# Performance work log

Measured on AMD Instinct MI355X. Metric: run time of the kernel, lower is better.

## Reference

```python
import math
import jax, jax.numpy as jnp
from jax import lax

D_MODEL = 1024
BATCH = 16
SEQ = 4096
DEPTH = 1

HEAD_DIM = 64
D_MIX = D_MODEL
A_HEADS = D_MIX // 2 // HEAD_DIM
A_KV = A_HEADS // 4
B_HEADS = D_MIX // 2 // HEAD_DIM
B_KV = B_HEADS // 4
D_A = A_HEADS * HEAD_DIM
D_B = B_HEADS * HEAD_DIM
KV_A = A_KV * HEAD_DIM
KV_B = B_KV * HEAD_DIM
N_HEADS_TOTAL = A_HEADS + B_HEADS
SWA_WINDOW = 128
ATTN_BLOCK = 128
CMP_LEN = 32
CMP_STRIDE = 16
CMP_HIDDEN = 256
SEL_LEN = 64
SEL_TOPK = 16
NSA_WINDOW = 512
NSA_Q_CHUNK = 32
N_NSA_BRANCHES = 3
N_BUCKETS = 32
MAX_DISTANCE = 128
FORCE_BONUS = 1e4
EPS = 1e-6
PROJ_SIZES = (D_A, KV_A, KV_A, D_A,
              D_B, KV_B, KV_B, KV_B, KV_B, KV_B, KV_B, D_B, B_HEADS * N_NSA_BRANCHES)
D_PROJ = sum(PROJ_SIZES)


def _split_points():
    pts, acc = [], 0
    for s in PROJ_SIZES[:-1]:
        acc += s
        pts.append(acc)
    return pts


def rms_norm(x, gain):
    xf = x.astype(jnp.float32)
    y = xf * lax.rsqrt(jnp.mean(xf * xf, -1, keepdims=True) + EPS)
    return (y * gain.astype(jnp.float32)).astype(x.dtype)


def qk_norm(t, gain):
    tf = t.astype(jnp.float32)
    return tf * lax.rsqrt(jnp.mean(tf * tf, -1, keepdims=True) + EPS) * gain.astype(jnp.float32)


def t5_bucket(dist):
    n = jnp.maximum(dist, 0)
    max_exact = N_BUCKETS // 2
    nf = jnp.maximum(n, 1).astype(jnp.float32)
    large = max_exact + (jnp.log(nf / max_exact) / math.log(MAX_DISTANCE / max_exact)
                         * (N_BUCKETS - max_exact)).astype(jnp.int32)
    large = jnp.minimum(large, N_BUCKETS - 1)
    return jnp.where(n < max_exact, n, large)


def masked_softmax(logits, mask, sink=None):
    z = jnp.where(mask, logits, -jnp.inf)
    m = jnp.max(z, -1, keepdims=True)
    if sink is not None:
        m = jnp.maximum(m, sink)
    m = jnp.where(jnp.isfinite(m), m, 0.0)
    e = jnp.where(mask, jnp.exp(z - m), 0.0)
    denom = jnp.sum(e, -1, keepdims=True)
    if sink is not None:
        denom = denom + jnp.exp(sink - m)
    return e / jnp.maximum(denom, 1e-30)


def banded_gqa(q, k, v, window, head_bias, sinks):
    Bn, S, H, D = q.shape
    G = k.shape[2]
    R = H // G
    nblk = S // ATTN_BLOCK
    span = window + ATTN_BLOCK
    kp = jnp.pad(k.astype(jnp.float32), ((0, 0), (window, 0), (0, 0), (0, 0)))
    vp = jnp.pad(v.astype(jnp.float32), ((0, 0), (window, 0), (0, 0), (0, 0)))
    qb = q.reshape(Bn, nblk, ATTN_BLOCK, G, R, D).transpose(1, 0, 2, 3, 4, 5)
    hb = head_bias.astype(jnp.float32)
    sink = None if sinks is None else sinks.astype(jnp.float32).reshape(G, R, 1, 1)
    q_off = jnp.arange(ATTN_BLOCK)
    k_off = jnp.arange(span)

    def block(args):
        qi, i = args
        start = i * ATTN_BLOCK
        kb = lax.dynamic_slice_in_dim(kp, start, span, axis=1)
        vb = lax.dynamic_slice_in_dim(vp, start, span, axis=1)
        t = start + q_off
        s = start - window + k_off
        dist = t[:, None] - s[None, :]
        mask = (dist >= 0) & (dist < window) & (s[None, :] >= 0)
        bias = hb[t5_bucket(dist)].reshape(ATTN_BLOCK, span, G, R).transpose(2, 3, 0, 1)
        logits = jnp.einsum('btgrd,bsgd->bgrts', qi, kb) + bias
        p = masked_softmax(logits, mask, sink)
        return jnp.einsum('bgrts,bsgd->btgrd', p, vb)

    out = lax.map(block, (qb, jnp.arange(nblk)))
    return out.transpose(1, 0, 2, 3, 4, 5).reshape(Bn, S, H, D)


def compress_blocks(t, pos, w1, w2):
    Bn, S, G, D = t.shape
    nc = (S - CMP_LEN) // CMP_STRIDE + 1
    idx = jnp.arange(nc)[:, None] * CMP_STRIDE + jnp.arange(CMP_LEN)[None, :]
    blocks = t[:, idx] + pos[None, None, :, None, :]
    flat = blocks.transpose(0, 1, 3, 2, 4).reshape(Bn, nc, G, CMP_LEN * D)
    return jax.nn.silu(flat @ w1) @ w2


def nsa_cmp_sel(q, k_cmp, v_cmp, k_sel, v_sel, head_bias):
    Bn, S, H, D = q.shape
    G = k_sel.shape[2]
    R = H // G
    nc = k_cmp.shape[1]
    ns = S // SEL_LEN
    topk = min(SEL_TOPK, ns)
    qc_len = NSA_Q_CHUNK
    nch = S // qc_len
    kc = k_cmp.astype(jnp.float32)
    vc = v_cmp.astype(jnp.float32)
    ks_b = k_sel.astype(jnp.float32).reshape(Bn, ns, SEL_LEN, G, D).transpose(0, 3, 1, 2, 4)
    vs_b = v_sel.astype(jnp.float32).reshape(Bn, ns, SEL_LEN, G, D).transpose(0, 3, 1, 2, 4)
    c_lo = jnp.arange(nc) * CMP_STRIDE
    c_end = c_lo + CMP_LEN - 1
    s_lo = jnp.arange(ns) * SEL_LEN
    overlap = jnp.clip(jnp.minimum(c_lo[:, None] + CMP_LEN, s_lo[None, :] + SEL_LEN)
                       - jnp.maximum(c_lo[:, None], s_lo[None, :]), 0, None).astype(jnp.float32) / CMP_LEN
    tbl = head_bias.astype(jnp.float32).reshape(N_BUCKETS, G, R).transpose(1, 0, 2)
    g_idx = jnp.arange(G)[None, :, None, None]
    blk = jnp.arange(ns)
    gather = jax.vmap(jax.vmap(lambda kb, ix: kb[ix]))
    qch = q.reshape(Bn, nch, qc_len, G, R, D).transpose(1, 0, 2, 3, 4, 5)

    def chunk(args):
        qi, i = args
        t = i * qc_len + jnp.arange(qc_len)
        logits_c = jnp.einsum('btgrd,bngd->bgrtn', qi, kc)
        p_c = masked_softmax(logits_c, c_end[None, :] <= t[:, None])
        o_cmp = jnp.einsum('bgrtn,bngd->btgrd', p_c, vc)
        imp = jnp.einsum('bgrtn,nj->bgtj', p_c, overlap)
        cur = t // SEL_LEN
        valid = blk[None, :] <= cur[:, None]
        forced = (blk[None, :] == 0) | (blk[None, :] == cur[:, None]) | (blk[None, :] == cur[:, None] - 1)
        score = jnp.where(valid, imp + jnp.where(forced, FORCE_BONUS, 0.0), -jnp.inf)
        _, sel = lax.top_k(score, topk)
        kg = gather(ks_b, sel).reshape(Bn, G, qc_len, topk * SEL_LEN, D)
        vg = gather(vs_b, sel).reshape(Bn, G, qc_len, topk * SEL_LEN, D)
        spos = (sel[..., None] * SEL_LEN + jnp.arange(SEL_LEN)).reshape(Bn, G, qc_len, topk * SEL_LEN)
        dist = t[None, None, :, None] - spos
        bias = tbl[g_idx, t5_bucket(dist)].transpose(0, 1, 4, 2, 3)
        logits_s = jnp.einsum('btgrd,bgtld->bgrtl', qi, kg) + bias
        p_s = masked_softmax(logits_s, (dist >= 0)[:, :, None])
        o_sel = jnp.einsum('bgrtl,bgtld->btgrd', p_s, vg)
        return o_cmp, o_sel

    o_cmp, o_sel = lax.map(chunk, (qch, jnp.arange(nch)))
    o_cmp = o_cmp.transpose(1, 0, 2, 3, 4, 5).reshape(Bn, S, H, D)
    o_sel = o_sel.transpose(1, 0, 2, 3, 4, 5).reshape(Bn, S, H, D)
    return o_cmp, o_sel


def hybrid_layer(x, c, w_ada, b_ada, norm_gain, w_in, b_nsa_gate, q_gain_a, k_gain_a, sinks,
                 q_gain_b, k_gain_cmp, k_gain_sel, k_gain_win, cmp_pos_k, cmp_pos_v,
                 w_cmp_k1, w_cmp_k2, w_cmp_v1, w_cmp_v2, w_out, rel_bias):
    Bn, S, _ = x.shape
    qscale = HEAD_DIM ** -0.5
    mod = jax.nn.silu(c) @ w_ada + b_ada
    shift, scale, gate = jnp.split(mod, 3, axis=-1)
    h = rms_norm(x, norm_gain) * (1 + scale[:, None, :]) + shift[:, None, :]
    proj = h @ w_in
    (q_a, k_a, v_a, z_a, q_b, kc, vc, ks, vs, kw, vw, z_b, g_b) = jnp.split(proj, _split_points(), axis=-1)
    heads = lambda t, n: t.reshape(Bn, S, n, HEAD_DIM)

    qa = qk_norm(heads(q_a, A_HEADS), q_gain_a) * qscale
    ka = qk_norm(heads(k_a, A_KV), k_gain_a)
    o_a = banded_gqa(qa, ka, heads(v_a, A_KV), SWA_WINDOW, rel_bias[:, :A_HEADS], sinks)

    bias_b = rel_bias[:, A_HEADS:]
    qb = qk_norm(heads(q_b, B_HEADS), q_gain_b) * qscale
    k_cmp = qk_norm(compress_blocks(heads(kc, B_KV), cmp_pos_k, w_cmp_k1, w_cmp_k2), k_gain_cmp)
    v_cmp = compress_blocks(heads(vc, B_KV), cmp_pos_v, w_cmp_v1, w_cmp_v2)
    k_sel = qk_norm(heads(ks, B_KV), k_gain_sel)
    k_win = qk_norm(heads(kw, B_KV), k_gain_win)
    o_cmp, o_sel = nsa_cmp_sel(qb, k_cmp, v_cmp, k_sel, heads(vs, B_KV), bias_b)
    o_win = banded_gqa(qb, k_win, heads(vw, B_KV), NSA_WINDOW, bias_b, None)
    gb = jax.nn.sigmoid((g_b + b_nsa_gate).astype(jnp.float32)).reshape(Bn, S, B_HEADS, N_NSA_BRANCHES, 1)
    o_b = gb[..., 0, :] * o_cmp + gb[..., 1, :] * o_sel + gb[..., 2, :] * o_win

    y = jnp.concatenate([o_a.reshape(Bn, S, D_A) * jax.nn.silu(z_a.astype(jnp.float32)),
                         o_b.reshape(Bn, S, D_B) * jax.nn.silu(z_b.astype(jnp.float32))], axis=-1)
    out = y.astype(x.dtype) @ w_out
    return x + gate[:, None, :] * out


def setup_inputs(seed: int = 0) -> dict:
    key = jax.random.key(seed)
    ks = jax.random.split(key, 24)
    nrm = lambda k, shape, s: jax.random.normal(k, shape, jnp.float32) * s
    gain = lambda k, shape: 1.0 + 0.1 * jax.random.normal(k, shape, jnp.float32)
    L = DEPTH
    return {
        "x": nrm(ks[0], (BATCH, SEQ, D_MODEL), 1.0),
        "c": nrm(ks[1], (BATCH, D_MODEL), 1.0),
        "w_ada": nrm(ks[2], (L, D_MODEL, 3 * D_MODEL), 0.5 * D_MODEL ** -0.5),
        "b_ada": nrm(ks[3], (L, 3 * D_MODEL), 0.01),
        "norm_gain": gain(ks[4], (L, D_MODEL)),
        "w_in": nrm(ks[5], (L, D_MODEL, D_PROJ), D_MODEL ** -0.5),
        "b_nsa_gate": nrm(ks[6], (L, B_HEADS * N_NSA_BRANCHES), 0.1),
        "q_gain_a": gain(ks[7], (L, HEAD_DIM)),
        "k_gain_a": gain(ks[8], (L, HEAD_DIM)),
        "sinks": nrm(ks[9], (L, A_HEADS), 1.0),
        "q_gain_b": gain(ks[10], (L, HEAD_DIM)),
        "k_gain_cmp": gain(ks[11], (L, HEAD_DIM)),
        "k_gain_sel": gain(ks[12], (L, HEAD_DIM)),
        "k_gain_win": gain(ks[13], (L, HEAD_DIM)),
        "cmp_pos_k": nrm(ks[14], (L, CMP_LEN, HEAD_DIM), 0.5),
        "cmp_pos_v": nrm(ks[15], (L, CMP_LEN, HEAD_DIM), 0.5),
        "w_cmp_k1": nrm(ks[16], (L, CMP_LEN * HEAD_DIM, CMP_HIDDEN), (CMP_LEN * HEAD_DIM) ** -0.5),
        "w_cmp_k2": nrm(ks[17], (L, CMP_HIDDEN, HEAD_DIM), CMP_HIDDEN ** -0.5),
        "w_cmp_v1": nrm(ks[18], (L, CMP_LEN * HEAD_DIM, CMP_HIDDEN), (CMP_LEN * HEAD_DIM) ** -0.5),
        "w_cmp_v2": nrm(ks[19], (L, CMP_HIDDEN, HEAD_DIM), CMP_HIDDEN ** -0.5),
        "w_out": nrm(ks[20], (L, D_MIX, D_MODEL), D_MIX ** -0.5),
        "rel_bias": nrm(ks[21], (N_BUCKETS, N_HEADS_TOTAL), 0.5),
    }


def reference(x, c, w_ada, b_ada, norm_gain, w_in, b_nsa_gate, q_gain_a, k_gain_a, sinks,
              q_gain_b, k_gain_cmp, k_gain_sel, k_gain_win, cmp_pos_k, cmp_pos_v,
              w_cmp_k1, w_cmp_k2, w_cmp_v1, w_cmp_v2, w_out, rel_bias):
    for l in range(DEPTH):
        x = hybrid_layer(x, c, w_ada[l], b_ada[l], norm_gain[l], w_in[l], b_nsa_gate[l],
                         q_gain_a[l], k_gain_a[l], sinks[l], q_gain_b[l], k_gain_cmp[l],
                         k_gain_sel[l], k_gain_win[l], cmp_pos_k[l], cmp_pos_v[l],
                         w_cmp_k1[l], w_cmp_k2[l], w_cmp_v1[l], w_cmp_v2[l], w_out[l], rel_bias)
    return x
```

## Files before the change

### kernel.hip

```cpp
#include <hip/hip_runtime.h>
#include <cstdio>
#include <cstdint>

#ifndef GEMM_ALIGN
#define GEMM_ALIGN true
#endif
#ifndef GEMM_SP2
#define GEMM_SP2 true
#endif
#ifndef N_LAUNCHES
#define N_LAUNCHES 1
#endif

#define DI __device__ __forceinline__
#define LAS __attribute__((address_space(3)))
typedef unsigned short bf16_t;
typedef short bf16x8 __attribute__((ext_vector_type(8)));
typedef short s16x4 __attribute__((ext_vector_type(4)));
typedef float f32x2 __attribute__((ext_vector_type(2)));
typedef float f32x4 __attribute__((ext_vector_type(4)));
typedef float f32x16 __attribute__((ext_vector_type(16)));
typedef unsigned u32x2 __attribute__((ext_vector_type(2)));
typedef unsigned u32x4 __attribute__((ext_vector_type(4)));
typedef __bf16 bf16x2v __attribute__((ext_vector_type(2)));

constexpr int NBATCH = 16, SEQ = 4096, M = NBATCH * SEQ, DM = 1024, NPROJ = 3096, NPADW = 3072;
constexpr float EPS = 1e-6f, LOG2E = 1.4426950408889634f;
constexpr size_t MiB = 1u << 20;
constexpr size_t WS_CTL = 0;
constexpr size_t CTL_BYTES = 32768;
constexpr size_t WS_MOD = 1 * MiB;
constexpr size_t WS_BIAS1 = WS_MOD + 256 * 1024;
constexpr size_t WS_TBL = WS_MOD + 512 * 1024;
constexpr size_t WS_W2T = 2 * MiB;
constexpr size_t WS_W1T = 3 * MiB;
constexpr size_t WS_WOUTT = 5 * MiB;
constexpr size_t WS_WINT = 7 * MiB;
constexpr size_t WS_KCMP = 14 * MiB;
constexpr size_t WS_VCMP = 15 * MiB;
constexpr size_t WS_GB = 16 * MiB;
constexpr size_t WS_H = 32 * MiB;
constexpr size_t WS_Y = 160 * MiB;
constexpr size_t WS_HM = 288 * MiB;
constexpr size_t WS_END = WS_HM + (size_t)48 * M * 64 * 2;
constexpr int LDS_BYTES = 148992;
constexpr int LDS_MISC = 148480;
constexpr int NTHREADS = 512;

struct Params {
    const float *x, *c, *w_ada, *b_ada, *norm_gain, *w_in, *b_gate, *q_gain_a, *k_gain_a, *sinks, *q_gain_b,
        *k_gain_cmp, *k_gain_sel, *k_gain_win, *cmp_pos_k, *cmp_pos_v, *w_cmp_k1, *w_cmp_k2, *w_cmp_v1, *w_cmp_v2, *w_out, *rel_bias;
    float* out; unsigned char* ws; int ph_lo, ph_hi;
};

DI unsigned pk2(float lo, float hi) { f32x2 v = {lo, hi}; bf16x2v b = __builtin_convertvector(v, bf16x2v); return __builtin_bit_cast(unsigned, b); }
DI float bflo(unsigned u) { return __builtin_bit_cast(float, u << 16); }
DI float bfhi(unsigned u) { return __builtin_bit_cast(float, u & 0xffff0000u); }
DI float ex2(float x) { return __builtin_amdgcn_exp2f(x); }
DI float rsq(float x) { return __builtin_amdgcn_rsqf(x); }
DI float sigm(float x) { return __builtin_amdgcn_rcpf(1.f + __builtin_amdgcn_exp2f(x * -LOG2E)); }
DI float wave_sum(float v) {
#pragma unroll
    for (int o = 1; o < 64; o <<= 1) v += __shfl_xor(v, o);
    return v;
}
DI f32x4 mfma16(bf16x8 a, bf16x8 b, f32x4 c) { return __builtin_amdgcn_mfma_f32_16x16x32_bf16(a, b, c, 0, 0, 0); }
DI f32x16 mfma32(bf16x8 a, bf16x8 b, f32x16 c) { return __builtin_amdgcn_mfma_f32_32x32x16_bf16(a, b, c, 0, 0, 0); }
DI int t5_bucket(int n) {
    if (n < 16) return n < 0 ? 0 : n;
    int b = 16;
    b += (n >= 19); b += (n >= 21); b += (n >= 24); b += (n >= 27); b += (n >= 31); b += (n >= 35); b += (n >= 40); b += (n >= 46);
    b += (n >= 52); b += (n >= 59); b += (n >= 67); b += (n >= 77); b += (n >= 87); b += (n >= 99); b += (n >= 113);
    return b;
}

#define XB_TMO      128
#define XB_XCNT(j)  (256  + 64 * (j))
#define XB_XSUB(j)  (1280 + 64 * (j))
#define XB_XGEN(j)  (2304 + 64 * (j))
#define XB_TOP      3328
#define XB_TOPGEN   3392
#define XCD_BAR_WORDS 3456
#define XB_SPIN_CAP (1u << 18)
DI unsigned xb_ld(unsigned* p)              { return __hip_atomic_load(p, __ATOMIC_RELAXED, __HIP_MEMORY_SCOPE_AGENT); }
DI unsigned xb_add(unsigned* p, unsigned v) { return __hip_atomic_fetch_add(p, v, __ATOMIC_RELAXED, __HIP_MEMORY_SCOPE_AGENT); }
DI unsigned xb_xcc_id() { return (unsigned)__builtin_amdgcn_s_getreg((3 << 11) | 20) & 0xFu; }
#define XB_SPIN(cond, bar) do { unsigned _sp = 0; while (cond) { __builtin_amdgcn_s_sleep(1); \
    if ((++_sp & 255u) == 0u) { if (xb_ld(&(bar)[XB_TMO])) break; if (_sp > XB_SPIN_CAP) { atomicAdd(&(bar)[XB_TMO], 1u); break; } } } } while (0)
struct XcdBarrier { unsigned* bar; unsigned x; volatile LAS unsigned* st; };
DI XcdBarrier xcd_barrier_post(unsigned* bar, volatile LAS unsigned* st) {
    XcdBarrier b; b.bar = bar; b.x = xb_xcc_id(); b.st = st;
    if (threadIdx.x == 0) (void)xb_add(&bar[XB_XCNT(b.x)], 1u);
    return b;
}
DI void xcd_barrier_complete(unsigned* bar, unsigned x, unsigned& nloc, unsigned& nx) {
    const unsigned G = gridDim.x * gridDim.y * gridDim.z;
    unsigned sum, cnt, mine, sp = 0u;
    for (;;) {
        sum = 0u; cnt = 0u; mine = 0u;
#pragma unroll
        for (unsigned j = 0; j < 16; ++j) { const unsigned c = xb_ld(&bar[XB_XCNT(j)]); sum += c; cnt += (c > 0u) ? 1u : 0u; mine = (j == x) ? c : mine; }
        if (sum == G) break;
        __builtin_amdgcn_s_sleep(1);
        if ((++sp & 255u) == 0u) { if (xb_ld(&bar[XB_TMO])) break; if (sp > XB_SPIN_CAP) { atomicAdd(&bar[XB_TMO], 1u); break; } }
    }
    nloc = mine > 0u ? mine : 1u; nx = cnt > 0u ? cnt : 1u;
}
DI void xcd_barrier(const XcdBarrier& b) {
    asm volatile("s_waitcnt vmcnt(0)" ::: "memory");
    __syncthreads();
    if (threadIdx.x == 0) {
        unsigned* bar = b.bar;
        __builtin_amdgcn_s_waitcnt(0);
        unsigned nloc = b.st[0], nx = b.st[1];
        if (nloc == 0u) { xcd_barrier_complete(bar, b.x, nloc, nx); b.st[0] = nloc; b.st[1] = nx; }
// ... 169 lines not shown
        else if (slot < 28) { gain = q_gain_b; extra = 0.125f * LOG2E; kind = 1; }
        else if (slot < 32) kind = 0;
        else if (slot < 34) { gain = k_gain_sel; kind = 1; }
        else if (slot < 36) kind = 0;
        else if (slot < 38) { gain = k_gain_win; kind = 1; }
        else if (slot < 40) kind = 0;
        else kind = 2;
        if (kind == 1) {
            f32x4 gv[2][2];
#pragma unroll
            for (int bj = 0; bj < 2; ++bj)
#pragma unroll
                for (int n = 0; n < 2; ++n) gv[bj][n] = *(const f32x4*)(gain + 32 * bj + 8 * fq + 4 * n);
#pragma unroll
            for (int ai = 0; ai < 2; ++ai)
#pragma unroll
                for (int m = 0; m < 4; ++m) {
                    float ss = 0.f;
#pragma unroll
                    for (int bj = 0; bj < 2; ++bj)
#pragma unroll
                        for (int n = 0; n < 2; ++n) { const f32x4 a = acc[ai][bj][m][n]; ss += (a.x * a.x + a.y * a.y) + (a.z * a.z + a.w * a.w); }
                    ss += __shfl_xor(ss, 16); ss += __shfl_xor(ss, 32);
                    const float rs = rsq(ss * (1.f / 64.f) + EPS) * extra;
#pragma unroll
                    for (int bj = 0; bj < 2; ++bj) { const f32x4 v0 = acc[ai][bj][m][0] * rs * gv[bj][0], v1 = acc[ai][bj][m][1] * rs * gv[bj][1];
                        u32x4 w; w.x = pk2(v0.x, v0.y); w.y = pk2(v0.z, v0.w); w.z = pk2(v1.x, v1.y); w.w = pk2(v1.z, v1.w);
                        *(u32x4*)(base + (size_t)(ai * 128 + m * 16) * 64 + 32 * bj) = w; }
                }
        } else {
#pragma unroll
            for (int ai = 0; ai < 2; ++ai)
#pragma unroll
                for (int m = 0; m < 4; ++m)
#pragma unroll
                    for (int bj = 0; bj < 2; ++bj) { f32x4 v0 = acc[ai][bj][m][0], v1 = acc[ai][bj][m][1];
                        if (kind == 2) { v0.x *= sigm(v0.x); v0.y *= sigm(v0.y); v0.z *= sigm(v0.z); v0.w *= sigm(v0.w);
                                         v1.x *= sigm(v1.x); v1.y *= sigm(v1.y); v1.z *= sigm(v1.z); v1.w *= sigm(v1.w); }
                        u32x4 w; w.x = pk2(v0.x, v0.y); w.y = pk2(v0.z, v0.w); w.z = pk2(v1.x, v1.y); w.w = pk2(v1.z, v1.w);
                        *(u32x4*)(base + (size_t)(ai * 128 + m * 16) * 64 + 32 * bj) = w; }
        }
    }
};
struct EpiOut {
    static constexpr int BHALF = 128;
    __host__ __device__ static int brow(int R) { return R; }
    const float* x; const float* mod; float* out;
    DI void operator()(const f32x4 (&acc)[2][2][4][2], const pg8::Unit& u, int wr, int wc, int fr, int fq) const {
        const int row0 = u.pm * 256 + wr * 64 + fr, col0 = u.pn * 256 + wc * 32 + 4 * fq;
        const float* gate = mod + (u.pm >> 4) * 3072 + 2048 + col0;
        f32x4 gv[2][2];
#pragma unroll
        for (int bj = 0; bj < 2; ++bj)
#pragma unroll
            for (int n = 0; n < 2; ++n) gv[bj][n] = *(const f32x4*)(gate + bj * 128 + n * 16);
        f32x4 xa[2][2][2], xb[2][2][2];
#define EO_OFF(q, mm) ((size_t)(row0 + ((q) >> 1) * 128 + (((q) & 1) * 2 + (mm)) * 16) * 1024 + col0)
#define EO_LOAD(XV, q) do { _Pragma("unroll") for (int mm = 0; mm < 2; ++mm) _Pragma("unroll") for (int bj = 0; bj < 2; ++bj) _Pragma("unroll") for (int n = 0; n < 2; ++n) \
            XV[mm][bj][n] = *(const f32x4*)(x + EO_OFF(q, mm) + bj * 128 + n * 16); } while (0)
#define EO_STORE(XV, q) do { _Pragma("unroll") for (int mm = 0; mm < 2; ++mm) _Pragma("unroll") for (int bj = 0; bj < 2; ++bj) _Pragma("unroll") for (int n = 0; n < 2; ++n) \
            *(f32x4*)(out + EO_OFF(q, mm) + bj * 128 + n * 16) = XV[mm][bj][n] + gv[bj][n] * acc[(q) >> 1][bj][((q) & 1) * 2 + mm][n]; } while (0)
        __builtin_amdgcn_s_waitcnt(0x0F70);
        EO_LOAD(xa, 0);
        __builtin_amdgcn_sched_barrier(0);
        EO_LOAD(xb, 1);
        __builtin_amdgcn_sched_barrier(0);
        EO_STORE(xa, 0);
        __builtin_amdgcn_sched_barrier(0);
        EO_LOAD(xa, 2);
        __builtin_amdgcn_sched_barrier(0);
        EO_STORE(xb, 1);
        __builtin_amdgcn_sched_barrier(0);
        EO_LOAD(xb, 3);
        __builtin_amdgcn_sched_barrier(0);
        EO_STORE(xa, 2);
        EO_STORE(xb, 3);
        asm volatile("" ::: "memory");
#undef EO_OFF
#undef EO_LOAD
#undef EO_STORE
    }
};

DI void p0_mod_a(const Params& p, char* lds, int ht) {
    float* sc = (float*)lds;
    for (int i = ht; i < 16384; i += 256) { const int b = i >> 10, k = i & 1023; const float cv = p.c[i]; sc[k * 16 + b] = cv * sigm(cv); }
}
DI void p0_mod_b(const Params& p, int item, char* lds, int ht) {
    const int col = ht & 15, kg = ht >> 4, n0 = item * 16;
    const float* sc = (const float*)lds; float* red = (float*)(lds + 65536);
    float acc[16];
#pragma unroll
    for (int b = 0; b < 16; ++b) acc[b] = 0.f;
#pragma unroll 1
    for (int c = 0; c < 4; ++c) {
        float wv[16];
#pragma unroll
        for (int kk = 0; kk < 16; ++kk) wv[kk] = p.w_ada[(size_t)(kg * 64 + c * 16 + kk) * 3072 + n0 + col];
#pragma unroll 4
        for (int kk = 0; kk < 16; ++kk) {
            const int k = kg * 64 + c * 16 + kk;
            const float w = wv[kk];
            const f32x4* s4 = (const f32x4*)(sc + k * 16);
#pragma unroll
            for (int q = 0; q < 4; ++q) { const f32x4 s = s4[q]; acc[4 * q] += s.x * w; acc[4 * q + 1] += s.y * w; acc[4 * q + 2] += s.z * w; acc[4 * q + 3] += s.w * w; }
        }
    }
#pragma unroll
    for (int b = 0; b < 16; ++b) { float a = acc[b]; a += __shfl_xor(a, 16); a += __shfl_xor(a, 32); if ((ht & 63) < 16) red[((ht >> 6) * 16 + b) * 16 + col] = a; }
}
DI void p0_mod_c(const Params& p, int item, char* lds, int ht, float* mod) {
    const int col = ht & 15, b = ht >> 4, n0 = item * 16; const float* red = (const float*)(lds + 65536);
    const float s = (red[(0 * 16 + b) * 16 + col] + red[(1 * 16 + b) * 16 + col]) + (red[(2 * 16 + b) * 16 + col] + red[(3 * 16 + b) * 16 + col]);
    mod[b * 3072 + n0 + col] = s + p.b_ada[n0 + col];
}
DI void p0_tr_a(const float* src, int N, int kb, int nb, char* lds, int ht) {
    float* t = (float*)lds; const int k0 = kb * 64, n0 = nb * 64;
#pragma unroll 4
    for (int i = 0; i < 16; ++i) { const int r = i * 4 + (ht >> 6), cc = ht & 63;
        t[r * 65 + cc] = (n0 + cc < N) ? src[(size_t)(k0 + r) * N + n0 + cc] : 0.f; }
}
DI void p0_tr_b(bf16_t* dst, int K, int kb, int nb, char* lds, int ht) {
    const float* t = (const float*)lds; const int k0 = kb * 64, n0 = nb * 64, n = ht >> 2, kc = (ht & 3) * 16;
    u32x4 o0, o1;
    o0.x = pk2(t[(kc + 0) * 65 + n], t[(kc + 1) * 65 + n]); o0.y = pk2(t[(kc + 2) * 65 + n], t[(kc + 3) * 65 + n]);
    o0.z = pk2(t[(kc + 4) * 65 + n], t[(kc + 5) * 65 + n]); o0.w = pk2(t[(kc + 6) * 65 + n], t[(kc + 7) * 65 + n]);
    o1.x = pk2(t[(kc + 8) * 65 + n], t[(kc + 9) * 65 + n]); o1.y = pk2(t[(kc + 10) * 65 + n], t[(kc + 11) * 65 + n]);
    o1.z = pk2(t[(kc + 12) * 65 + n], t[(kc + 13) * 65 + n]); o1.w = pk2(t[(kc + 14) * 65 + n], t[(kc + 15) * 65 + n]);
    u32x4* d = (u32x4*)(dst + (size_t)(n0 + n) * K + k0 + kc); d[0] = o0; d[1] = o1;
}
DI void p0_b1_a(const Params& p, int item, char* lds, int ht) {
    const int kv = item >> 2, n0 = (item & 3) * 64, col = ht & 63, kg = ht >> 6;
    const float* pos = kv ? p.cmp_pos_v : p.cmp_pos_k; const float* w1 = kv ? p.w_cmp_v1 : p.w_cmp_k1;
    float a = 0.f;
#pragma unroll 8
    for (int kk = 0; kk < 512; ++kk) { const int k = kg * 512 + kk; a += pos[k] * w1[(size_t)k * 256 + n0 + col]; }
    ((float*)lds)[kg * 64 + col] = a;
}
DI void p0_b1_b(int item, char* lds, int ht, float* bias1) {
    const float* red = (const float*)lds; const int kv = item >> 2, n0 = (item & 3) * 64;
    if (ht < 64) bias1[kv * 256 + n0 + ht] = (red[ht] + red[64 + ht]) + (red[128 + ht] + red[192 + ht]);
}
DI void p0_tbl(const Params& p, int kind, int ht, float* T) {
    const float* gq = kind == 0 ? p.q_gain_a : p.q_gain_b; const float* gk = kind == 0 ? p.k_gain_a : (kind == 1 ? p.k_gain_sel : p.k_gain_win);
    const int head0 = kind == 0 ? 0 : 8;
    float gm = 0.f;
    for (int d = 0; d < 64; ++d) gm = fmaxf(gm, fabsf(gq[d] * gk[d]));
    for (int idx = ht; idx < 8 * 464; idx += 256) { const int r = idx / 464, rem = idx - r * 464, cp = rem / 232, i = rem - cp * 232;
        int dist = 191 - i - cp; dist = dist < 0 ? 0 : (dist > 128 ? 128 : dist);
        float bm = 0.f;
        for (int bk = 0; bk < 32; ++bk) bm = fmaxf(bm, p.rel_bias[bk * 16 + head0 + r]);
        const float shift = 8.f * gm + bm;
        T[(kind * 8 + r) * 464 + rem] = (p.rel_bias[t5_bucket(dist) * 16 + head0 + r] - shift) * LOG2E;
        if (rem == 0) T[3 * 8 * 464 + kind * 8 + r] = shift; }
    if (ht == 0) T[3 * 8 * 464 + 25 + kind] = -8.f * gm * LOG2E;
    if (kind == 0 && ht == 0) { float gc = 0.f; for (int d = 0; d < 64; ++d) gc = fmaxf(gc, fabsf(p.q_gain_b[d] * p.k_gain_cmp[d])); T[3 * 8 * 464 + 24] = -8.f * gc * LOG2E; }
}
DI void phase0(const Params& p, char* lds0) {
    float* mod = (float*)(p.ws + WS_MOD); float* bias1 = (float*)(p.ws + WS_BIAS1);
    bf16_t* WinT = (bf16_t*)(p.ws + WS_WINT); bf16_t* WoutT = (bf16_t*)(p.ws + WS_WOUTT);
    bf16_t* W1T = (bf16_t*)(p.ws + WS_W1T); bf16_t* W2T = (bf16_t*)(p.ws + WS_W2T);
    constexpr int I_MOD = 192, I_TBL = 3, I_B1 = 8, I_WIN = 16 * 48, I_WOUT = 16 * 16, I_W1 = 32 * 4, I_W2 = 4;
    constexpr int NITEMS = I_MOD + I_TBL + I_B1 + I_WIN + I_WOUT + 2 * I_W1 + 2 * I_W2;
    const int half = threadIdx.x >> 8, ht = threadIdx.x & 255;
    char* lds = lds0 + half * 73728;
    for (int it = blockIdx.x; 2 * it < NITEMS; it += gridDim.x) {
        const int item = 2 * it + half; const bool valid = item < NITEMS;
        int r = item, type = -1, a = 0;
        const float* src = nullptr; bf16_t* dst = nullptr; int K = 0, N = 0, kb = 0, nb = 0;
        if (valid) {
            if (r < I_MOD) { type = 0; a = r; }
            else if ((r -= I_MOD) < I_TBL) { type = 3; a = r; }
            else if ((r -= I_TBL) < I_B1) { type = 1; a = r; }
            else if ((r -= I_B1) < I_WIN) { type = 2; src = p.w_in; dst = WinT; K = 1024; N = NPROJ; kb = r / 48; nb = r % 48; }
            else if ((r -= I_WIN) < I_WOUT) { type = 2; src = p.w_out; dst = WoutT; K = 1024; N = 1024; kb = r / 16; nb = r % 16; }
            else if ((r -= I_WOUT) < I_W1) { type = 2; src = p.w_cmp_k1; dst = W1T; K = 2048; N = 256; kb = r / 4; nb = r % 4; }
            else if ((r -= I_W1) < I_W1) { type = 2; src = p.w_cmp_v1; dst = W1T + 256 * 2048; K = 2048; N = 256; kb = r / 4; nb = r % 4; }
            else if ((r -= I_W1) < I_W2) { type = 2; src = p.w_cmp_k2; dst = W2T; K = 256; N = 64; kb = r; nb = 0; }
            else { r -= I_W2; type = 2; src = p.w_cmp_v2; dst = W2T + 64 * 256; K = 256; N = 64; kb = r; nb = 0; }
        }
        if (type == 0) p0_mod_a(p, lds, ht); else if (type == 3) p0_tbl(p, a, ht, (float*)(p.ws + WS_TBL));
        __syncthreads();
        if (type == 0) p0_mod_b(p, a, lds, ht); else if (type == 1) p0_b1_a(p, a, lds, ht); else if (type == 2) p0_tr_a(src, N, kb, nb, lds, ht);
        __syncthreads();
        if (type == 0) p0_mod_c(p, a, lds, ht, mod); else if (type == 1) p0_b1_b(a, lds, ht, bias1); else if (type == 2) p0_tr_b(dst, K, kb, nb, lds, ht);
        __syncthreads();
    }
}

constexpr int L1_AB = 0, L1_WG = 8192, L1_WGS = 2064  , L1_WGROWS = 25  , L1_SS = L1_WG + L1_WGROWS * L1_WGS,
              L1_ACCS = 36  , L1_ACCB = 2 * 128 * L1_ACCS * 4, L1_ACC = L1_SS + 2 * 1024, L1_VB = L1_ACC + 2 * L1_ACCB, L1_END = L1_VB + 128;
static_assert(L1_END <= 147456 && L1_SS % 16 == 0 && L1_ACC % 16 == 0, "P1 LDS map");
DI void phase1(const Params& p, char* lds) {
    bf16_t* H = (bf16_t*)(p.ws + WS_H); float* GB = (float*)(p.ws + WS_GB); const float* mod = (const float*)(p.ws + WS_MOD);
    float* AB = (float*)(lds + L1_AB); float* VB = (float*)(lds + L1_VB);
    for (int rt = blockIdx.x; rt < M / 256; rt += gridDim.x) {
        int tid_ = threadIdx.x; asm volatile("" : "+v"(tid_));
        const int tid = tid_, lane = tid & 63, w = tid >> 6, tok = lane & 15, kq = lane >> 4;
        const int b = rt >> 4;
        const float* shift = mod + b * 3072; const float* scale = shift + 1024;
        __syncthreads();
        for (int k = tid; k < 1024; k += NTHREADS) { AB[k] = p.norm_gain[k] * (1.f + scale[k]); AB[1024 + k] = shift[k]; }
        __syncthreads();
        { const int c = tid & 31, kc = tid >> 5; float av = 0.f;
#pragma unroll 8
          for (int it = 0; it < 64; ++it) { const int k = kc + 16 * it; const float wr = c < 24 ? p.w_in[(size_t)k * NPROJ + 3072 + c] : 0.f;
              av += AB[1024 + k] * wr;
              if (c < L1_WGROWS) *(bf16_t*)(lds + L1_WG + c * L1_WGS + k * 2) = (bf16_t)(pk2(wr * AB[k], 0.f) & 0xffffu); }
          ((float*)(lds + L1_ACC))[kc * 32 + c] = av; }
        __syncthreads();
        if (tid < 32) { float a = 0.f; for (int kc = 0; kc < 16; ++kc) a += ((const float*)(lds + L1_ACC))[kc * 32 + tid]; VB[tid] = a + (tid < 24 ? p.b_gate[tid] : 0.f); }
        __syncthreads();
        const float* xb = p.x + ((size_t)rt * 256 + tok) * 1024 + 128 * w + 8 * kq;
        const char* wgA = lds + L1_WG + tok * L1_WGS + (128 * w + 8 * kq) * 2;
        const char* wgB = lds + L1_WG + (tok < 8 ? 16 + tok : 24) * L1_WGS + (128 * w + 8 * kq) * 2;
        f32x4 xsa[2][4][2], xsb[2][4][2];
#pragma unroll
        for (int r = 0; r < 2; ++r)
#pragma unroll
            for (int s = 0; s < 4; ++s) { xsa[r][s][0] = *(const f32x4*)(xb + r * 16 * 1024 + 32 * s); xsa[r][s][1] = *(const f32x4*)(xb + r * 16 * 1024 + 32 * s + 4); }
        auto step = [&](f32x4 (&xv)[2][4][2], f32x4 (&xl)[2][4][2], const int g) {
            if (g + 1 < 8) { const float* xg = xb + (size_t)(g + 1) * 32 * 1024;
#pragma unroll
                for (int r = 0; r < 2; ++r)
#pragma unroll
                    for (int s = 0; s < 4; ++s) { xl[r][s][0] = *(const f32x4*)(xg + r * 16 * 1024 + 32 * s); xl[r][s][1] = *(const f32x4*)(xg + r * 16 * 1024 + 32 * s + 4); } }
            float* SS = (float*)(lds + L1_SS + (g & 1) * 1024); float* ACC = (float*)(lds + L1_ACC + (g & 1) * L1_ACCB);
            float ss[2] = {0.f, 0.f}; f32x4 a0[2], a1[2];
#pragma unroll
            for (int r = 0; r < 2; ++r) { a0[r] = (f32x4){0.f, 0.f, 0.f, 0.f}; a1[r] = (f32x4){0.f, 0.f, 0.f, 0.f}; }
#pragma unroll
            for (int s = 0; s < 4; ++s) {
                const bf16x8 wf0 = *(const bf16x8*)(wgA + 64 * s), wf1 = *(const bf16x8*)(wgB + 64 * s);
#pragma unroll
                for (int r = 0; r < 2; ++r) {
                    const f32x4 u = xv[r][s][0], v = xv[r][s][1];
                    ss[r] += (u.x * u.x + u.y * u.y) + (u.z * u.z + u.w * u.w) + (v.x * v.x + v.y * v.y) + (v.z * v.z + v.w * v.w);
                    u32x4 pb; pb.x = pk2(u.x, u.y); pb.y = pk2(u.z, u.w); pb.z = pk2(v.x, v.y); pb.w = pk2(v.z, v.w);
                    const bf16x8 xf = __builtin_bit_cast(bf16x8, pb);
                    a0[r] = mfma16(wf0, xf, a0[r]); a1[r] = mfma16(wf1, xf, a1[r]);
                }
            }
#pragma unroll
            for (int r = 0; r < 2; ++r) {
                float t = ss[r]; t += __shfl_xor(t, 16); t += __shfl_xor(t, 32);
                if (kq == 0) SS[r * 128 + w * 16 + tok] = t;
                float* ar = ACC + (r * 128 + w * 16 + tok) * L1_ACCS + 4 * kq;
                *(f32x4*)ar = a0[r]; *(f32x4*)(ar + 16) = a1[r];
            }
            __syncthreads();
            float rstd[2];
#pragma unroll
            for (int r = 0; r < 2; ++r) { float t = 0.f;
#pragma unroll
                for (int ww = 0; ww < 8; ++ww) t += SS[r * 128 + ww * 16 + tok];
                rstd[r] = rsq(t * (1.f / 1024.f) + EPS); }
            bf16_t* hrow = H + ((size_t)rt * 256 + g * 32 + tok) * 1024 + 128 * w + 8 * kq;
#pragma unroll
            for (int s = 0; s < 4; ++s) { const int k = 128 * w + 32 * s + 8 * kq;
                const f32x4 g0 = *(const f32x4*)(AB + k), g1 = *(const f32x4*)(AB + k + 4), s0 = *(const f32x4*)(AB + 1024 + k), s1 = *(const f32x4*)(AB + 1024 + k + 4);
#pragma unroll
                for (int r = 0; r < 2; ++r) {
                    const f32x4 h0 = xv[r][s][0] * rstd[r] * g0 + s0, h1 = xv[r][s][1] * rstd[r] * g1 + s1;
                    u32x4 o; o.x = pk2(h0.x, h0.y); o.y = pk2(h0.z, h0.w); o.z = pk2(h1.x, h1.y); o.w = pk2(h1.z, h1.w);
                    *(u32x4*)(hrow + r * 16 * 1024 + 32 * s) = o; } }
            { const int t32 = tid >> 4, cp = tid & 15;
              const float* SSr = SS + (t32 >> 4) * 128 + (t32 & 15); const float* ACr = ACC + ((t32 >> 4) * 128 + (t32 & 15)) * L1_ACCS + cp;
              float t = 0.f, v0 = 0.f, v1 = 0.f;
#pragma unroll
              for (int ww = 0; ww < 8; ++ww) { t += SSr[ww * 16]; v0 += ACr[ww * 16 * L1_ACCS]; v1 += ACr[ww * 16 * L1_ACCS + 16]; }
              const float rs = rsq(t * (1.f / 1024.f) + EPS);
              float* gp = GB + ((size_t)rt * 256 + g * 32 + t32) * 24 + cp;
              gp[0] = sigm(rs * v0 + VB[cp]);
              if (cp < 8) gp[16] = sigm(rs * v1 + VB[16 + cp]); }
        };
#pragma unroll 1
        for (int g = 0; g < 8; g += 2) { step(xsa, xsb, g); step(xsb, xsa, g + 1); }
    }
}

DI void p3_pair(const Params& p, int it, char* lds, int tid) {
    const int lane = tid & 63, wv = tid >> 6, half = wv >> 2, w = wv & 3, ht = tid & 255;
    const int kv = it & 1, combo = 2 * (it >> 1) + half, ct = combo & 7, bg = combo >> 3, b = bg >> 1, g = bg & 1;
    const bf16_t* HM = (const bf16_t*)(p.ws + WS_HM);
    const int slot = (kv ? 30 : 28) + g;
// ... 469 lines not shown
```

Baseline: 1.356 ms.

## Split adaLN modulation GEMV over K-quarters with partial sums reduced in phase1

Restructures the phase-0 adaLN conditioning GEMV. Each work item now covers a quarter of K and 64 output columns, using float4 weight loads and register-blocked accumulation, and writes partial sums to a new workspace buffer. Phase 1 then adds the four partials plus the bias when it builds the shift and scale vectors, and one tile per batch writes the gate vector. The positional-bias GEMV is also split into more, smaller items with register-prefetched weights. The aim is to shorten the serial phase-0 critical path, at the cost of an extra reduction and extra global reads in phase 1.

```diff
diff --git a/kernel.hip b/kernel.hip
--- a/kernel.hip
+++ b/kernel.hip
@@ -31,6 +31,7 @@
 constexpr size_t CTL_BYTES = 32768;
 constexpr size_t WS_MOD = 1 * MiB;
 constexpr size_t WS_BIAS1 = WS_MOD + 256 * 1024;
+constexpr size_t WS_MODP = 24 * MiB;
 constexpr size_t WS_TBL = WS_MOD + 512 * 1024;
 constexpr size_t WS_W2T = 2 * MiB;
 constexpr size_t WS_W1T = 3 * MiB;
@@ -366,37 +367,50 @@
     }
 };
 
-DI void p0_mod_a(const Params& p, char* lds, int ht) {
+DI void p0_mod_a(const Params& p, int item, char* lds, int ht) {
     float* sc = (float*)lds;
-    for (int i = ht; i < 16384; i += 256) { const int b = i >> 10, k = i & 1023; const float cv = p.c[i]; sc[k * 16 + b] = cv * sigm(cv); }
+    const int k0 = (item / 48) * 256;
+    float cv[16];
+#pragma unroll
+    for (int j = 0; j < 16; ++j) { const int i = ht + 256 * j; cv[j] = p.c[(i >> 8) * 1024 + k0 + (i & 255)]; }
+#pragma unroll
+    for (int j = 0; j < 16; ++j) { const int i = ht + 256 * j; sc[(i & 255) * 16 + (i >> 8)] = cv[j] * sigm(cv[j]); }
 }
 DI void p0_mod_b(const Params& p, int item, char* lds, int ht) {
-    const int col = ht & 15, kg = ht >> 4, n0 = item * 16;
-    const float* sc = (const float*)lds; float* red = (float*)(lds + 65536);
-    float acc[16];
-#pragma unroll
-    for (int b = 0; b < 16; ++b) acc[b] = 0.f;
+    const int cgi = ht & 15, kg = ht >> 4, lane = ht & 63, n0 = (item % 48) * 64, k0 = (item / 48) * 256;
+    const float* sc = (const float*)lds; float* red = (float*)(lds + 16384);
+    f32x4 acc[16];
+#pragma unroll
+    for (int b = 0; b < 16; ++b) acc[b] = (f32x4){0.f, 0.f, 0.f, 0.f};
+    f32x4 wa[8], wb[8];
+#pragma unroll
+    for (int kk = 0; kk < 8; ++kk) wa[kk] = *(const f32x4*)(p.w_ada + (size_t)(k0 + kg * 16 + kk) * 3072 + n0 + 4 * cgi);
+#pragma unroll
+    for (int kk = 0; kk < 8; ++kk) wb[kk] = *(const f32x4*)(p.w_ada + (size_t)(k0 + kg * 16 + 8 + kk) * 3072 + n0 + 4 * cgi);
 #pragma unroll 1
-    for (int c = 0; c < 4; ++c) {
-        float wv[16];
-#pragma unroll
-        for (int kk = 0; kk < 16; ++kk) wv[kk] = p.w_ada[(size_t)(kg * 64 + c * 16 + kk) * 3072 + n0 + col];
-#pragma unroll 4
-        for (int kk = 0; kk < 16; ++kk) {
-            const int k = kg * 64 + c * 16 + kk;
-            const float w = wv[kk];
-            const f32x4* s4 = (const f32x4*)(sc + k * 16);
-#pragma unroll
-            for (int q = 0; q < 4; ++q) { const f32x4 s = s4[q]; acc[4 * q] += s.x * w; acc[4 * q + 1] += s.y * w; acc[4 * q + 2] += s.z * w; acc[4 * q + 3] += s.w * w; }
-        }
-    }
-#pragma unroll
-    for (int b = 0; b < 16; ++b) { float a = acc[b]; a += __shfl_xor(a, 16); a += __shfl_xor(a, 32); if ((ht & 63) < 16) red[((ht >> 6) * 16 + b) * 16 + col] = a; }
-}
-DI void p0_mod_c(const Params& p, int item, char* lds, int ht, float* mod) {
-    const int col = ht & 15, b = ht >> 4, n0 = item * 16; const float* red = (const float*)(lds + 65536);
-    const float s = (red[(0 * 16 + b) * 16 + col] + red[(1 * 16 + b) * 16 + col]) + (red[(2 * 16 + b) * 16 + col] + red[(3 * 16 + b) * 16 + col]);
-    mod[b * 3072 + n0 + col] = s + p.b_ada[n0 + col];
+    for (int c = 0; c < 2; ++c) {
+#pragma unroll
+        for (int kk = 0; kk < 8; ++kk) {
+            const f32x4* s4 = (const f32x4*)(sc + (kg * 16 + c * 8 + kk) * 16);
+            const f32x4 w = wa[kk];
+#pragma unroll
+            for (int q = 0; q < 4; ++q) { const f32x4 sv = s4[q]; acc[4 * q] += w * sv.x; acc[4 * q + 1] += w * sv.y; acc[4 * q + 2] += w * sv.z; acc[4 * q + 3] += w * sv.w; }
+        }
+#pragma unroll
+        for (int kk = 0; kk < 8; ++kk) wa[kk] = wb[kk];
+    }
+    const int r = (ht >> 6) * 2 + ((lane >> 4) & 1);
+#pragma unroll
+    for (int b = 0; b < 16; ++b) { f32x4 a = acc[b];
+        a.x += __shfl_xor(a.x, 32); a.y += __shfl_xor(a.y, 32); a.z += __shfl_xor(a.z, 32); a.w += __shfl_xor(a.w, 32);
+        if (lane < 32) *(f32x4*)(red + (r * 16 + b) * 64 + 4 * cgi) = a; }
+}
+DI void p0_mod_c(const Params& p, int item, char* lds, int ht) {
+    const int cgi = ht & 15, b = ht >> 4, n0 = (item % 48) * 64, kq = item / 48; const float* red = (const float*)(lds + 16384);
+    f32x4 sacc = {0.f, 0.f, 0.f, 0.f};
+#pragma unroll
+    for (int r = 0; r < 8; ++r) sacc += *(const f32x4*)(red + (r * 16 + b) * 64 + 4 * cgi);
+    *(f32x4*)((float*)(p.ws + WS_MODP) + ((size_t)kq * 16 + b) * 3072 + n0 + 4 * cgi) = sacc;
 }
 DI void p0_tr_a(const float* src, int N, int kb, int nb, char* lds, int ht) {
     float* t = (float*)lds; const int k0 = kb * 64, n0 = nb * 64;
@@ -414,16 +428,25 @@
     u32x4* d = (u32x4*)(dst + (size_t)(n0 + n) * K + k0 + kc); d[0] = o0; d[1] = o1;
 }
 DI void p0_b1_a(const Params& p, int item, char* lds, int ht) {
-    const int kv = item >> 2, n0 = (item & 3) * 64, col = ht & 63, kg = ht >> 6;
+    const int kv = item >> 4, n0 = (item & 15) * 16, col = ht & 15, kg = ht >> 4;
     const float* pos = kv ? p.cmp_pos_v : p.cmp_pos_k; const float* w1 = kv ? p.w_cmp_v1 : p.w_cmp_k1;
     float a = 0.f;
-#pragma unroll 8
-    for (int kk = 0; kk < 512; ++kk) { const int k = kg * 512 + kk; a += pos[k] * w1[(size_t)k * 256 + n0 + col]; }
-    ((float*)lds)[kg * 64 + col] = a;
+#pragma unroll 1
+    for (int c = 0; c < 4; ++c) {
+        float wv[32];
+#pragma unroll
+        for (int kk = 0; kk < 32; ++kk) wv[kk] = w1[(size_t)(kg * 128 + c * 32 + kk) * 256 + n0 + col];
+#pragma unroll
+        for (int kk = 0; kk < 32; ++kk) a += pos[kg * 128 + c * 32 + kk] * wv[kk];
+    }
+    ((float*)lds)[kg * 16 + col] = a;
 }
 DI void p0_b1_b(int item, char* lds, int ht, float* bias1) {
-    const float* red = (const float*)lds; const int kv = item >> 2, n0 = (item & 3) * 64;
-    if (ht < 64) bias1[kv * 256 + n0 + ht] = (red[ht] + red[64 + ht]) + (red[128 + ht] + red[192 + ht]);
+    const float* red = (const float*)lds; const int kv = item >> 4, n0 = (item & 15) * 16;
+    if (ht < 16) { float a = 0.f;
+#pragma unroll
+        for (int kg = 0; kg < 16; ++kg) a += red[kg * 16 + ht];
+        bias1[kv * 256 + n0 + ht] = a; }
 }
 DI void p0_tbl(const Params& p, int kind, int ht, float* T) {
     const float* gq = kind == 0 ? p.q_gain_a : p.q_gain_b; const float* gk = kind == 0 ? p.k_gain_a : (kind == 1 ? p.k_gain_sel : p.k_gain_win);
@@ -441,10 +464,10 @@
     if (kind == 0 && ht == 0) { float gc = 0.f; for (int d = 0; d < 64; ++d) gc = fmaxf(gc, fabsf(p.q_gain_b[d] * p.k_gain_cmp[d])); T[3 * 8 * 464 + 24] = -8.f * gc * LOG2E; }
 }
 DI void phase0(const Params& p, char* lds0) {
-    float* mod = (float*)(p.ws + WS_MOD); float* bias1 = (float*)(p.ws + WS_BIAS1);
+    float* bias1 = (float*)(p.ws + WS_BIAS1);
     bf16_t* WinT = (bf16_t*)(p.ws + WS_WINT); bf16_t* WoutT = (bf16_t*)(p.ws + WS_WOUTT);
     bf16_t* W1T = (bf16_t*)(p.ws + WS_W1T); bf16_t* W2T = (bf16_t*)(p.ws + WS_W2T);
-    constexpr int I_MOD = 192, I_TBL = 3, I_B1 = 8, I_WIN = 16 * 48, I_WOUT = 16 * 16, I_W1 = 32 * 4, I_W2 = 4;
+    constexpr int I_MOD = 192, I_TBL = 3, I_B1 = 32, I_WIN = 16 * 48, I_WOUT = 16 * 16, I_W1 = 32 * 4, I_W2 = 4;
     constexpr int NITEMS = I_MOD + I_TBL + I_B1 + I_WIN + I_WOUT + 2 * I_W1 + 2 * I_W2;
     const int half = threadIdx.x >> 8, ht = threadIdx.x & 255;
     char* lds = lds0 + half * 73728;
@@ -463,11 +486,11 @@
             else if ((r -= I_W1) < I_W2) { type = 2; src = p.w_cmp_k2; dst = W2T; K = 256; N = 64; kb = r; nb = 0; }
             else { r -= I_W2; type = 2; src = p.w_cmp_v2; dst = W2T + 64 * 256; K = 256; N = 64; kb = r; nb = 0; }
         }
-        if (type == 0) p0_mod_a(p, lds, ht); else if (type == 3) p0_tbl(p, a, ht, (float*)(p.ws + WS_TBL));
+        if (type == 0) p0_mod_a(p, a, lds, ht); else if (type == 3) p0_tbl(p, a, ht, (float*)(p.ws + WS_TBL));
         __syncthreads();
         if (type == 0) p0_mod_b(p, a, lds, ht); else if (type == 1) p0_b1_a(p, a, lds, ht); else if (type == 2) p0_tr_a(src, N, kb, nb, lds, ht);
         __syncthreads();
-        if (type == 0) p0_mod_c(p, a, lds, ht, mod); else if (type == 1) p0_b1_b(a, lds, ht, bias1); else if (type == 2) p0_tr_b(dst, K, kb, nb, lds, ht);
+        if (type == 0) p0_mod_c(p, a, lds, ht); else if (type == 1) p0_b1_b(a, lds, ht, bias1); else if (type == 2) p0_tr_b(dst, K, kb, nb, lds, ht);
         __syncthreads();
     }
 }
@@ -476,15 +499,24 @@
               L1_ACCS = 36  , L1_ACCB = 2 * 128 * L1_ACCS * 4, L1_ACC = L1_SS + 2 * 1024, L1_VB = L1_ACC + 2 * L1_ACCB, L1_END = L1_VB + 128;
 static_assert(L1_END <= 147456 && L1_SS % 16 == 0 && L1_ACC % 16 == 0, "P1 LDS map");
 DI void phase1(const Params& p, char* lds) {
-    bf16_t* H = (bf16_t*)(p.ws + WS_H); float* GB = (float*)(p.ws + WS_GB); const float* mod = (const float*)(p.ws + WS_MOD);
+    bf16_t* H = (bf16_t*)(p.ws + WS_H); float* GB = (float*)(p.ws + WS_GB); float* mod = (float*)(p.ws + WS_MOD);
     float* AB = (float*)(lds + L1_AB); float* VB = (float*)(lds + L1_VB);
     for (int rt = blockIdx.x; rt < M / 256; rt += gridDim.x) {
         int tid_ = threadIdx.x; asm volatile("" : "+v"(tid_));
         const int tid = tid_, lane = tid & 63, w = tid >> 6, tok = lane & 15, kq = lane >> 4;
         const int b = rt >> 4;
-        const float* shift = mod + b * 3072; const float* scale = shift + 1024;
-        __syncthreads();
-        for (int k = tid; k < 1024; k += NTHREADS) { AB[k] = p.norm_gain[k] * (1.f + scale[k]); AB[1024 + k] = shift[k]; }
+        const float* mp = (const float*)(p.ws + WS_MODP) + b * 3072;
+        __syncthreads();
+        for (int k = tid; k < 1024; k += NTHREADS) {
+            float sh = p.b_ada[k], sl = p.b_ada[1024 + k];
+#pragma unroll
+            for (int q = 0; q < 4; ++q) { sh += mp[(size_t)q * 16 * 3072 + k]; sl += mp[(size_t)q * 16 * 3072 + 1024 + k]; }
+            AB[k] = p.norm_gain[k] * (1.f + sl); AB[1024 + k] = sh; }
+        if ((rt & 15) == 0) {
+            for (int k = tid; k < 1024; k += NTHREADS) { float gt = p.b_ada[2048 + k];
+#pragma unroll
+                for (int q = 0; q < 4; ++q) gt += mp[(size_t)q * 16 * 3072 + 2048 + k];
+                mod[b * 3072 + 2048 + k] = gt; } }
         __syncthreads();
         { const int c = tid & 31, kc = tid >> 5; float av = 0.f;
 #pragma unroll 8
```

Measured after the change: 1.336 ms. Within noise of the previous version (-1.5%).
